# Kernel tuning notes

Hardware: AMD Instinct MI355X
Metric: run time of the kernel (lower is better)

## Reference

```python
"""Hybrid bidirectional encoder trunk, DEPTH consecutive layers.

Per layer (pre-RMSNorm, plain residual adds):
  x = x + 1/2 * SwiGLU_1(RMSNorm(x))            # macaron half-step FFN before mixing
  x = x + Mixer_l(RMSNorm(x))                  # token mixing
  x = x + 1/2 * SwiGLU_2(RMSNorm(x))            # macaron half-step FFN after mixing
Even layers: Mixer = one combined q/k/v projection whose columns are split between
  A: LongNet-style mixture of dilated sliding windows (8 heads; every head evaluates the
     (128,1), (512,4), (2048,16) patterns, combined by softmax denominators), and
  B: banded grouped-query attention, +-128 tokens, learned per-head sink logit (8 q heads / 2 kv heads);
  both use symmetric ALiBi; head outputs concatenated into one output projection.
Odd layers: Mixer = C: 2-D neighbourhood attention over the (ROWS x GRID_W) token grid,
  min(8,ROWS) x 16 clamped window, learned per-head 2-D relative position bias (16 heads).
Final RMSNorm.
Input x: (BATCH, SEQ, D_MODEL) float32; output: (BATCH, SEQ, D_MODEL).
"""
import math
import jax, jax.numpy as jnp
from jax import lax

D_MODEL = 2048
BATCH = 4
SEQ = 2048
DEPTH = 4

HEAD_DIM = 128
D_FF = 5632
MACARON_WEIGHT = 0.5
RMS_EPS = 1e-6
NEG_INF = -1e30

A_HEADS = 8
A_PATTERNS = ((128, 1), (512, 4), (2048, 16))
A_BLOCK = 64
B_HEADS = 8
B_KV_HEADS = 2
B_HALF_WINDOW = 128
B_BLOCK = 128
C_HEADS = 16
GRID_W = 64
C_KR_MAX = 8
C_KC = 16
C_QR_MAX = 8
C_QC = 16

AB_WIDTH = (A_HEADS + B_HEADS) * HEAD_DIM
AB_IN = 3 * A_HEADS * HEAD_DIM + B_HEADS * HEAD_DIM + 2 * B_KV_HEADS * HEAD_DIM
C_WIDTH = C_HEADS * HEAD_DIM
C_IN = 3 * C_WIDTH
N_EVEN = (DEPTH + 1) // 2
N_ODD = DEPTH // 2


def _rmsnorm(x, g):
    x32 = x.astype(jnp.float32)
    y = x32 * lax.rsqrt(jnp.mean(x32 * x32, axis=-1, keepdims=True) + RMS_EPS)
    return (y * g.astype(jnp.float32)).astype(x.dtype)


def _swiglu(h, w_gate, w_up, w_down):
    return (jax.nn.silu(h @ w_gate) * (h @ w_up)) @ w_down


def _alibi_slopes(n):
    return 2.0 ** (-8.0 * jnp.arange(1, n + 1, dtype=jnp.float32) / n)


def _banded_attention(q, k, v, half_window, block, slopes, dist_scale, sink=None):
    '''Bidirectional banded attention with symmetric ALiBi.
    q: (..., Hkv, G, L, Dh); k, v: (..., Hkv, L, Dh); slopes: (Hkv, G); sink: (Hkv, G) or None.
    Query l attends to keys l' with |l - l'| <= half_window, bias -slope * dist_scale * |l - l'|.
    Returns output (..., Hkv, G, L, Dh) and log softmax denominator (..., Hkv, G, L) in float32.'''
    L, dh = q.shape[-2], q.shape[-1]
    nb = L // block
    kw = block + 2 * half_window
    pad = [(0, 0)] * (k.ndim - 2) + [(half_window, half_window), (0, 0)]
    kp = jnp.pad(k, pad)
    vp = jnp.pad(v, pad)
    kidx = jnp.arange(nb)[:, None] * block + jnp.arange(kw)[None, :]
    kb = jnp.take(kp, kidx, axis=-2)
    vb = jnp.take(vp, kidx, axis=-2)
    qb = q.reshape(q.shape[:-2] + (nb, block, dh))
    s = jnp.einsum('...hgnqd,...hnkd->...hgnqk', qb, kb).astype(jnp.float32) * (dh ** -0.5)
    qpos = jnp.arange(L).reshape(nb, block)
    kpos = kidx - half_window
    dist = jnp.abs(qpos[:, :, None] - kpos[:, None, :])
    valid = (dist <= half_window) & (kpos >= 0)[:, None, :] & (kpos < L)[:, None, :]
    bias = -slopes[:, :, None, None, None] * (dist * dist_scale).astype(jnp.float32)
    s = jnp.where(valid, s + bias, NEG_INF)
    m = jnp.max(s, axis=-1)
    if sink is not None:
        sink32 = sink.astype(jnp.float32)[:, :, None, None]
        m = jnp.maximum(m, sink32)
    p = jnp.exp(s - m[..., None])
    denom = jnp.sum(p, axis=-1)
    if sink is not None:
        denom = denom + jnp.exp(sink32 - m)
    o = jnp.einsum('...hgnqk,...hnkd->...hgnqd', (p / denom[..., None]).astype(v.dtype), vb)
    lse = m + jnp.log(denom)
    return o.reshape(q.shape), lse.reshape(q.shape[:-1])


def _dilated_mixture(q, k, v, slopes):
    B, S, H, dh = q.shape
    outs, lses = [], []
    for window, r in A_PATTERNS:
        L = S // r
        def to_res(t):
            return t.reshape(B, L, r, H, dh).transpose(0, 2, 3, 1, 4)
        o, lse = _banded_attention(to_res(q)[:, :, :, None], to_res(k), to_res(v),
                                   window // (2 * r), math.gcd(L, A_BLOCK), slopes[:, None], r)
        outs.append(o[:, :, :, 0].transpose(0, 3, 1, 2, 4).reshape(B, S, H, dh))
        lses.append(lse[:, :, :, 0].transpose(0, 3, 1, 2).reshape(B, S, H))
    w = jax.nn.softmax(jnp.stack(lses), axis=0)
    out = jnp.sum(w[..., None] * jnp.stack(outs).astype(jnp.float32), axis=0)
    return out.astype(q.dtype)


def _windowed_gqa_sink(q, k, v, sink):
    B, S, hq, dh = q.shape
    grp = hq // B_KV_HEADS
    qg = q.reshape(B, S, B_KV_HEADS, grp, dh).transpose(0, 2, 3, 1, 4)
    kt = k.transpose(0, 2, 1, 3)
    vt = v.transpose(0, 2, 1, 3)
    slopes = _alibi_slopes(hq).reshape(B_KV_HEADS, grp)
    o, _ = _banded_attention(qg, kt, vt, B_HALF_WINDOW, B_BLOCK, slopes, 1,
                             sink.reshape(B_KV_HEADS, grp))
    return o.transpose(0, 3, 1, 2, 4).reshape(B, S, hq, dh)


def _neighbourhood_attention(q, k, v, rpb):
    B, S, H, dh = q.shape
    rows = S // GRID_W
    kr = min(C_KR_MAX, rows)
    qr = math.gcd(rows, C_QR_MAX)
    span_r = min(rows, kr + qr - 1)
    span_c = min(GRID_W, C_KC + C_QC - 1)
    nrb, ncb = rows // qr, GRID_W // C_QC
    qrow = jnp.arange(rows)
    qcol = jnp.arange(GRID_W)
    row_start = jnp.clip(qrow - kr // 2, 0, rows - kr)
    col_start = jnp.clip(qcol - C_KC // 2, 0, GRID_W - C_KC)
    rb_start = jnp.clip(jnp.arange(nrb) * qr - kr // 2, 0, rows - span_r)
    cb_start = jnp.clip(jnp.arange(ncb) * C_QC - C_KC // 2, 0, GRID_W - span_c)
    kr_idx = rb_start[:, None] + jnp.arange(span_r)[None, :]
    kc_idx = cb_start[:, None] + jnp.arange(span_c)[None, :]

    def gather_kv(t):
        g = jnp.take(t.reshape(B, rows, GRID_W, H, dh), kr_idx, axis=1)
        g = jnp.take(g, kc_idx, axis=3)
        return g.transpose(0, 5, 1, 3, 2, 4, 6).reshape(B, H, nrb, ncb, span_r * span_c, dh)

    kb = gather_kv(k)
    vb = gather_kv(v)
    qb = q.reshape(B, nrb, qr, ncb, C_QC, H, dh).transpose(0, 5, 1, 3, 2, 4, 6)
    qb = qb.reshape(B, H, nrb, ncb, qr * C_QC, dh)
    s = jnp.einsum('bhnmqd,bhnmkd->bhnmqk', qb, kb).astype(jnp.float32) * (dh ** -0.5)

    kr_b = kr_idx[:, None, :]
    rs = row_start.reshape(nrb, qr)[:, :, None]
    in_r = (kr_b >= rs) & (kr_b < rs + kr)
    dr = kr_b - qrow.reshape(nrb, qr)[:, :, None]
    kc_b = kc_idx[:, None, :]
    cs = col_start.reshape(ncb, C_QC)[:, :, None]
    in_c = (kc_b >= cs) & (kc_b < cs + C_KC)
    dc = kc_b - qcol.reshape(ncb, C_QC)[:, :, None]
    ri = jnp.clip(dr + C_KR_MAX - 1, 0, 2 * C_KR_MAX - 2)
    ci = jnp.clip(dc + C_KC - 1, 0, 2 * C_KC - 2)
    bias = rpb.astype(jnp.float32)[:, ri[:, :, :, None, None, None], ci[None, None, None]]
    mask = in_r[:, :, :, None, None, None] & in_c[None, None, None]
    bias = jnp.where(mask[None], bias, NEG_INF)
    bias = bias.transpose(0, 1, 4, 2, 5, 3, 6).reshape(H, nrb, ncb, qr * C_QC, span_r * span_c)
    p = jax.nn.softmax(s + bias[None], axis=-1)
    o = jnp.einsum('bhnmqk,bhnmkd->bhnmqd', p.astype(v.dtype), vb)
    o = o.reshape(B, H, nrb, ncb, qr, C_QC, dh).transpose(0, 2, 4, 3, 5, 1, 6)
    return o.reshape(B, S, H, dh)


def _mixer_ab(h, w_in, w_out, sink):
    B, S, _ = h.shape
    da, db, dkv = A_HEADS * HEAD_DIM, B_HEADS * HEAD_DIM, B_KV_HEADS * HEAD_DIM
    proj = h @ w_in
    qa, ka, va, qb, kb, vb = jnp.split(
        proj, [da, 2 * da, 3 * da, 3 * da + db, 3 * da + db + dkv], axis=-1)
    heads_a = lambda t: t.reshape(B, S, A_HEADS, HEAD_DIM)
    oa = _dilated_mixture(heads_a(qa), heads_a(ka), heads_a(va), _alibi_slopes(A_HEADS))
    ob = _windowed_gqa_sink(qb.reshape(B, S, B_HEADS, HEAD_DIM),
                            kb.reshape(B, S, B_KV_HEADS, HEAD_DIM),
                            vb.reshape(B, S, B_KV_HEADS, HEAD_DIM), sink)
    o = jnp.concatenate([oa.reshape(B, S, da), ob.reshape(B, S, db)], axis=-1)
    return o @ w_out


def _mixer_c(h, w_in, w_out, rpb):
    B, S, _ = h.shape
    q, k, v = jnp.split(h @ w_in, 3, axis=-1)
    heads = lambda t: t.reshape(B, S, C_HEADS, HEAD_DIM)
    o = _neighbourhood_attention(heads(q), heads(k), heads(v), rpb)
    return o.reshape(B, S, C_WIDTH) @ w_out


def setup_inputs(seed: int = 0) -> dict:
    key = jax.random.key(seed)
    ks = jax.random.split(key, 14)
    f32 = jnp.float32
    D, F = D_MODEL, D_FF
    nrm = lambda k, shape: jax.random.normal(k, shape, f32)
    return {
        'x': nrm(ks[0], (BATCH, SEQ, D)),
        'ffn_norm': 1.0 + 0.02 * nrm(ks[1], (DEPTH, 2, D)),
        'ffn_w_gate': nrm(ks[2], (DEPTH, 2, D, F)) * D ** -0.5,
        'ffn_w_up': nrm(ks[3], (DEPTH, 2, D, F)) * D ** -0.5,
        'ffn_w_down': nrm(ks[4], (DEPTH, 2, F, D)) * F ** -0.5,
        'mix_norm': 1.0 + 0.02 * nrm(ks[5], (DEPTH, D)),
        'ab_w_in': nrm(ks[6], (N_EVEN, D, AB_IN)) * D ** -0.5,
        'ab_w_out': nrm(ks[7], (N_EVEN, AB_WIDTH, D)) * AB_WIDTH ** -0.5,
        'ab_sink': 0.5 * nrm(ks[8], (N_EVEN, B_HEADS)),
        'c_w_in': nrm(ks[9], (N_ODD, D, C_IN)) * D ** -0.5,
        'c_w_out': nrm(ks[10], (N_ODD, C_WIDTH, D)) * C_WIDTH ** -0.5,
        'c_rpb': 0.1 * nrm(ks[11], (N_ODD, C_HEADS, 2 * C_KR_MAX - 1, 2 * C_KC - 1)),
        'final_norm': 1.0 + 0.02 * nrm(ks[12], (D,)),
    }


def reference(x, ffn_norm, ffn_w_gate, ffn_w_up, ffn_w_down, mix_norm, ab_w_in, ab_w_out,
              ab_sink, c_w_in, c_w_out, c_rpb, final_norm):
    for layer in range(DEPTH):
        h = _rmsnorm(x, ffn_norm[layer, 0])
        x = x + MACARON_WEIGHT * _swiglu(h, ffn_w_gate[layer, 0], ffn_w_up[layer, 0], ffn_w_down[layer, 0])
        h = _rmsnorm(x, mix_norm[layer])
        i = layer // 2
        if layer % 2 == 0:
            x = x + _mixer_ab(h, ab_w_in[i], ab_w_out[i], ab_sink[i])
        else:
            x = x + _mixer_c(h, c_w_in[i], c_w_out[i], c_rpb[i])
        h = _rmsnorm(x, ffn_norm[layer, 1])
        x = x + MACARON_WEIGHT * _swiglu(h, ffn_w_gate[layer, 1], ffn_w_up[layer, 1], ffn_w_down[layer, 1])
    return _rmsnorm(x, final_norm)
```

## Files before the change

kernel.hip:

```cpp
#include <hip/hip_runtime.h>
#include <cstdio>
#include <cstdint>

#ifndef PROBE_ABL
#define PROBE_ABL 0
#endif
#ifndef RESID_F16
#define RESID_F16 1
#endif

namespace pg8 {
#define PG8_LAS __attribute__((address_space(3)))
typedef unsigned short bf16_t;
typedef short bf16x8 __attribute__((ext_vector_type(8)));
typedef _Float16 f16x8 __attribute__((ext_vector_type(8)));
typedef _Float16 f16x4 __attribute__((ext_vector_type(4)));
typedef float f32x4 __attribute__((ext_vector_type(4)));
typedef unsigned u32x4 __attribute__((ext_vector_type(4)));
constexpr int BM = 256, BK = 64, HALF = 128, HTB = HALF * BK * 2  , STAGE_BYTES = 8 * HTB, NXCD = 8, WGM = 8;

__host__ __device__ __forceinline__ int lds_byte(int r, int c) { const int st = (r >> 4) * 2 + (c >> 5), rr = r & 15, cc = c & 31, ob = rr * 64 + cc * 2; return st * 1024 + (ob ^ (((ob >> 9) & 1) << 5)); }
__host__ __device__ __forceinline__ void stage_rc(int b, int& R, int& C) { const int st = b / 1024, sb = b % 1024, swz = sb ^ (((sb >> 9) & 1) << 5); R = (st >> 1) * 16 + swz / 64; C = (st & 1) * 32 + (swz % 64) / 2; }
__host__ __device__ __forceinline__ int perm32(int rho) { const int n = rho >> 4, i = rho & 15; return 8 * (i >> 2) + 4 * n + (i & 3); }

// ... 28 lines not shown
    gssq_t* a = (gssq_t*)ssq + row0;
    asm volatile("global_load_dwordx2 %0, %1, off" : "=v"(p.v[0][0]) : "v"(a));
    asm volatile("global_load_dwordx2 %0, %1, off offset:128" : "=v"(p.v[0][1]) : "v"(a));
    asm volatile("global_load_dwordx2 %0, %1, off offset:256" : "=v"(p.v[0][2]) : "v"(a));
    asm volatile("global_load_dwordx2 %0, %1, off offset:384" : "=v"(p.v[0][3]) : "v"(a));
    asm volatile("global_load_dwordx2 %0, %1, off offset:1024" : "=v"(p.v[1][0]) : "v"(a));
    asm volatile("global_load_dwordx2 %0, %1, off offset:1152" : "=v"(p.v[1][1]) : "v"(a));
    asm volatile("global_load_dwordx2 %0, %1, off offset:1280" : "=v"(p.v[1][2]) : "v"(a));
    asm volatile("global_load_dwordx2 %0, %1, off offset:1408" : "=v"(p.v[1][3]) : "v"(a));
}
__device__ __forceinline__ void pre_ssq_wait(PreSsq& p) {
    asm volatile("s_waitcnt vmcnt(16)" : "+v"(p.v[0][0]), "+v"(p.v[0][1]), "+v"(p.v[0][2]), "+v"(p.v[0][3]), "+v"(p.v[1][0]), "+v"(p.v[1][1]), "+v"(p.v[1][2]), "+v"(p.v[1][3]) :: "memory");
}
__device__ __forceinline__ void rows_rstd(const PreSsq& p, float (&rs)[2][4]) {
#pragma unroll
    for (int ai = 0; ai < 2; ++ai)
#pragma unroll
        for (int m = 0; m < 4; ++m) rs[ai][m] = __builtin_amdgcn_rsqf(ssq_val(p.v[ai][m]) * (1.0f / 2048.0f) + 1e-6f);
}
typedef __attribute__((address_space(1))) u32x4 gu32x4;
struct EpiBf16 {
    static constexpr bool PERM = true, AFTER_DRAIN = false, HAS_INIT = false, HAS_PRE = true;
    typedef PreSsq Pre;
    bf16_t* O; int ldc; const ssq_t* ssq;
    __device__ __forceinline__ void pre_issue(Pre& p, const Unit& u, int wr, int wc, int fr, int fq) const { pre_ssq_issue(p, ssq, u.pm * BM + wr * 64 + fr); }
    __device__ __forceinline__ void pre_wait(Pre& p) const { pre_ssq_wait(p); }
    __device__ __forceinline__ void operator()(const f32x4 (&acc)[2][2][4][2], const Unit& u, int wr, int wc, int fr, int fq, const Pre& pre) const {
        const int row0 = u.pm * BM + wr * 64 + fr; const int col0 = u.pn * BM + wc * 32 + 8 * fq;
        float rsv[2][4]; rows_rstd(pre, rsv);
#pragma unroll
        for (int ai = 0; ai < 2; ++ai)
#pragma unroll
            for (int m = 0; m < 4; ++m) { const int row = row0 + ai * HALF + m * 16; const float rs = rsv[ai][m]; bf16_t* rowp = O + (size_t)row * ldc + col0;
#pragma unroll
                for (int bj = 0; bj < 2; ++bj) { const f32x4 v0 = acc[ai][bj][m][0] * rs, v1 = acc[ai][bj][m][1] * rs;
                    u32x4 w; w.x = cvt_pk_bf16(v0[0], v0[1]); w.y = cvt_pk_bf16(v0[2], v0[3]); w.z = cvt_pk_bf16(v1[0], v1[1]); w.w = cvt_pk_bf16(v1[2], v1[3]);
                    *(gu32x4*)(rowp + bj * HALF) = w; } }
    }
};
struct EpiSwiglu {
    static constexpr bool PERM = true, AFTER_DRAIN = false, HAS_INIT = false, HAS_PRE = true;
    typedef PreSsq Pre;
    bf16_t* O; int ldc; const ssq_t* ssq;
    __device__ __forceinline__ void pre_issue(Pre& p, const Unit& u, int wr, int wc, int fr, int fq) const { pre_ssq_issue(p, ssq, u.pm * BM + wr * 64 + fr); }
    __device__ __forceinline__ void pre_wait(Pre& p) const { pre_ssq_wait(p); }
    __device__ __forceinline__ void operator()(const f32x4 (&acc)[2][2][4][2], const Unit& u, int wr, int wc, int fr, int fq, const Pre& pre) const {
        const int row0 = u.pm * BM + wr * 64 + fr; const int col0 = u.pn * HALF + wc * 32 + 8 * fq;
        float rsv[2][4]; rows_rstd(pre, rsv);
#pragma unroll
        for (int ai = 0; ai < 2; ++ai)
#pragma unroll
            for (int m = 0; m < 4; ++m) { const int row = row0 + ai * HALF + m * 16; const float rs = rsv[ai][m]; bf16_t* rowp = O + (size_t)row * ldc + col0;
                float r[8];
#pragma unroll
                for (int n = 0; n < 2; ++n)
#pragma unroll
                    for (int j = 0; j < 4; ++j) { const float g = acc[ai][0][m][n][j] * rs, up = acc[ai][1][m][n][j] * rs;
                        r[n * 4 + j] = g * __builtin_amdgcn_rcpf(1.0f + __expf(-g)) * up; }
                u32x4 w; w.x = cvt_pk_bf16(r[0], r[1]); w.y = cvt_pk_bf16(r[2], r[3]); w.z = cvt_pk_bf16(r[4], r[5]); w.w = cvt_pk_bf16(r[6], r[7]);
                *(gu32x4*)rowp = w; }
    }
};
struct EpiResidH {
    static constexpr bool PERM = true, AFTER_DRAIN = false, HAS_INIT = false, HAS_PRE = true;
    struct Pre { f16x8 t[2][2]; };
    const bf16_t* xin; int ldc; float scale; bf16_t* xb; ssq_t* ssq_out;
    __device__ __forceinline__ unsigned lane_off(const Unit& u, int wr, int wc, int fr, int fq) const { return (unsigned)(((u.pm * BM + wr * 64 + fr) * ldc + u.pn * BM + wc * 32 + 8 * fq) * 2); }
    __device__ __forceinline__ void issue_batch(f16x8 (&t)[2][2], unsigned voff, int ai, int mp) const {
        const char* xr = (const char*)xin; asm volatile("" : "+s"(xr));
#pragma unroll
        for (int mm = 0; mm < 2; ++mm) { const char* sb = xr + (size_t)((ai * HALF + (2 * mp + mm) * 16) * ldc) * 2;
            asm volatile("global_load_dwordx4 %0, %1, %2" : "=v"(t[mm][0]) : "v"(voff), "s"(sb));
            asm volatile("global_load_dwordx4 %0, %1, %2 offset:256" : "=v"(t[mm][1]) : "v"(voff), "s"(sb)); }
    }
    __device__ __forceinline__ void pre_issue(Pre& p, const Unit& u, int wr, int wc, int fr, int fq) const { issue_batch(p.t, lane_off(u, wr, wc, fr, fq), 0, 0); }
    __device__ __forceinline__ void pre_wait(Pre& p) const { asm volatile("s_waitcnt vmcnt(16)" : "+v"(p.t[0][0]), "+v"(p.t[0][1]), "+v"(p.t[1][0]), "+v"(p.t[1][1]) :: "memory"); }
    __device__ __forceinline__ void batch(f32x4 (&acc)[2][2][4][2], const f16x8 (&t)[2][2], int ai, int mp, int row0, int col0, int fq, ssq_t (&olds)[8], float sc, bf16_t* xb, ssq_t* ssq_out) const {
        typedef __attribute__((address_space(1))) f16x8 gf16x8;
#pragma unroll
        for (int mm = 0; mm < 2; ++mm) { const int m = 2 * mp + mm, row = row0 + ai * HALF + m * 16; const size_t off = (size_t)row * ldc + col0; float s = 0.f;
#pragma unroll
            for (int bj = 0; bj < 2; ++bj) { const f16x8 b8 = t[mm][bj];
                const f32x4 y0 = __builtin_convertvector(__builtin_shufflevector(b8, b8, 0, 1, 2, 3), f32x4) + acc[ai][bj][m][0] * sc, y1 = __builtin_convertvector(__builtin_shufflevector(b8, b8, 4, 5, 6, 7), f32x4) + acc[ai][bj][m][1] * sc;
                const f16x4 h0 = __builtin_convertvector(y0, f16x4), h1 = __builtin_convertvector(y1, f16x4);
                *(gf16x8*)(xb + off + bj * HALF) = __builtin_shufflevector(h0, h1, 0, 1, 2, 3, 4, 5, 6, 7);
                const f32x4 z0 = __builtin_convertvector(h0, f32x4), z1 = __builtin_convertvector(h1, f32x4);
                s += ((z0[0] * z0[0] + z0[1] * z0[1]) + (z0[2] * z0[2] + z0[3] * z0[3])) + ((z1[0] * z1[0] + z1[1] * z1[1]) + (z1[2] * z1[2] + z1[3] * z1[3])); }
            { const int ln_ = lane_id_here(); s += xor_shfl(s, 16, ln_); s += xor_shfl(s, 32, ln_); }
            olds[ai * 4 + m] = 0;
            if (fq == 0) olds[ai * 4 + m] = __hip_atomic_fetch_add((__attribute__((address_space(1))) ssq_t*)(ssq_out + row), ssq_fix(s), __ATOMIC_RELAXED, __HIP_MEMORY_SCOPE_AGENT); }
    }
#define EPI_WAITB(n, t) asm volatile("s_waitcnt vmcnt(" #n ")" : "+v"(t[0][0]), "+v"(t[0][1]), "+v"(t[1][0]), "+v"(t[1][1]) :: "memory")
    __device__ __forceinline__ void operator()(f32x4 (&acc)[2][2][4][2], const Unit& u, int wr, int wc, int fr, int fq, const Pre& pre) const {
        const int row0 = u.pm * BM + wr * 64 + fr, col0 = u.pn * BM + wc * 32 + 8 * fq;
        const unsigned voff = lane_off(u, wr, wc, fr, fq);
        f16x8 t1[2][2], t2[2][2], t3[2][2];
        issue_batch(t1, voff, 0, 1); issue_batch(t2, voff, 1, 0); issue_batch(t3, voff, 1, 1);
        ssq_t olds[8];
        float sc = scale; bf16_t* xo = xb; ssq_t* so = ssq_out; asm volatile("" : "+s"(sc), "+s"(xo), "+s"(so));
        batch(acc, pre.t, 0, 0, row0, col0, fq, olds, sc, xo, so);
        EPI_WAITB(12, t1);
        batch(acc, t1, 0, 1, row0, col0, fq, olds, sc, xo, so);
        EPI_WAITB(12, t2);
        batch(acc, t2, 1, 0, row0, col0, fq, olds, sc, xo, so);
        EPI_WAITB(12, t3);
        batch(acc, t3, 1, 1, row0, col0, fq, olds, sc, xo, so);
#pragma unroll
        for (int i = 0; i < 8; ++i) asm volatile("" :: "v"(olds[i]));
    }
#undef EPI_WAITB
};

template <class Epi, class Sched, bool ALIGN_EPI = false, bool SP2 = false, int ABL = 0  , bool F16 = false  >
__device__ __forceinline__ void gemm_phase(PG8_LAS unsigned char* lds, const Gemm g, const Sched& S, const Epi& E, int tid_in) {
    int tid_ = tid_in; asm volatile("" : "+v"(tid_));
    const int tid = tid_, wid = __builtin_amdgcn_readfirstlane(tid >> 6), lane = tid & 63, wr = wid >> 2, wc = wid & 3, fr = lane & 15, fq = lane >> 4;
    const int K = g.K, nt = K / BK;
    unsigned voffA[2], voffB[2];
#pragma unroll
    for (int i = 0; i < 2; ++i) { const int R = 8 * (wid + 8 * i) + (lane >> 3), C = (((lane & 7) ^ ((R >> 1) & 7)) << 3); const int Rb = Epi::PERM ? ((R & ~31) + perm32(R & 31)) : R;
        voffA[i] = (unsigned)(R * K + C) * 2u; voffB[i] = (unsigned)(Rb * K + C) * 2u; }
    const unsigned kstep = (unsigned)(BK * 2);
    const unsigned hstep = (unsigned)HALF * (unsigned)K * 2u;
    const unsigned tstep = 2u * hstep;
    const __amdgpu_buffer_rsrc_t rA = __builtin_amdgcn_make_buffer_rsrc((void*)g.A, 0, 0x7ffffff0, 0x00020000), rB = __builtin_amdgcn_make_buffer_rsrc((void*)g.Bt, 0, 0x7ffffff0, 0x00020000);
    const unsigned ldsw = (unsigned)wid * 1024u;
    const int arow = wr * 64 + fr, brow = wc * 32 + fr;
    const int aoff0 = arow * 128 + ((fq ^ ((arow >> 1) & 7)) << 4), aoff1 = aoff0 ^ 64, boff0 = brow * 128 + ((fq ^ ((brow >> 1) & 7)) << 4), boff1 = boff0 ^ 64;
#define PG8_SA(b, h) (((b) * 2 + (h)) * HTB)
#define PG8_SB(b, h) ((4 + (b) * 2 + (h)) * HTB)
#define PG8_STAGE(bufoff, rsrc, goff, voff) do { if (ABL != 2) _Pragma("unroll") for (int _i = 0; _i < 2; ++_i) \
        __builtin_amdgcn_raw_ptr_buffer_load_lds(rsrc, (PG8_LAS void*)(lds + (bufoff) + ldsw + _i * 8192), 16, (voff)[_i], (int)(goff), 0, 0); } while (0)
#define PG8_LDA(dst, b, h) do { if (ABL != 3) _Pragma("unroll") for (int m = 0; m < 4; ++m) { dst[m][0] = *(const PG8_LAS bf16x8*)(lds + PG8_SA(b, h) + aoff0 + m * 2048); dst[m][1] = *(const PG8_LAS bf16x8*)(lds + PG8_SA(b, h) + aoff1 + m * 2048); } } while (0)
#define PG8_LDB(dst, b, h) do { if (ABL != 3) _Pragma("unroll") for (int n = 0; n < 2; ++n) { dst[n][0] = *(const PG8_LAS bf16x8*)(lds + PG8_SB(b, h) + boff0 + n * 2048); dst[n][1] = *(const PG8_LAS bf16x8*)(lds + PG8_SB(b, h) + boff1 + n * 2048); } } while (0)
#define PG8_MMA(ai, bj, At, Bt) do { __builtin_amdgcn_s_setprio(1); _Pragma("unroll") for (int m = 0; m < 4; ++m) _Pragma("unroll") for (int n = 0; n < 2; ++n) _Pragma("unroll") for (int k = 0; k < 2; ++k) { \
        if (ABL == 5) { if (((m & 1) == 0)) acc32[((ai) * 2 + (bj)) * 2 + (m >> 1)] = __builtin_amdgcn_mfma_f32_32x32x16_bf16(Bt[n][k], At[m][k], acc32[((ai) * 2 + (bj)) * 2 + (m >> 1)], 0, 0, 0); else asm volatile("" :: "v"(Bt[n][k]), "v"(At[m][k])); } \
        else if (ABL != 1) { if (F16) acc[ai][bj][m][n] = __builtin_amdgcn_mfma_f32_16x16x32_f16(__builtin_bit_cast(f16x8, Bt[n][k]), __builtin_bit_cast(f16x8, At[m][k]), acc[ai][bj][m][n], 0, 0, 0); \
            else acc[ai][bj][m][n] = __builtin_amdgcn_mfma_f32_16x16x32_bf16(Bt[n][k], At[m][k], acc[ai][bj][m][n], 0, 0, 0); } else asm volatile("" :: "v"(Bt[n][k]), "v"(At[m][k])); } __builtin_amdgcn_s_setprio(0); } while (0)
#define PG8_WAIT_V(n) asm volatile("s_waitcnt vmcnt(" #n ")" ::: "memory")
#define PG8_WAIT_L(n) asm volatile("s_waitcnt lgkmcnt(" #n ")" ::: "memory")
#define PG8_BAR __builtin_amdgcn_s_barrier()
#define PG8_SCHED __builtin_amdgcn_sched_barrier(0)
    Unit cur, nxt; int ui = 0;
    if (!S.next(0, cur)) return;
    f32x4 acc[2][2][4][2];
    if constexpr (Epi::HAS_INIT) E.init(acc, cur, wr, wc, fr, fq);
    else {
#pragma unroll
    for (int a = 0; a < 2; ++a)
#pragma unroll
        for (int b = 0; b < 2; ++b)
#pragma unroll
            for (int m = 0; m < 4; ++m)
#pragma unroll
                for (int n = 0; n < 2; ++n) acc[a][b][m][n] = (f32x4){0.f, 0.f, 0.f, 0.f};
    }
    bf16x8 At[4][2], B0[2][2], B1[2][2];
    typename Epi::Pre pre = {};
    typedef float f32x16_t __attribute__((ext_vector_type(16))); f32x16_t acc32[8];
    if (ABL == 5) { _Pragma("unroll") for (int i = 0; i < 8; ++i) _Pragma("unroll") for (int r = 0; r < 16; ++r) acc32[i][r] = 0.f; }
    if (ABL == 3) { _Pragma("unroll") for (int m = 0; m < 4; ++m) _Pragma("unroll") for (int k = 0; k < 2; ++k) At[m][k] = (bf16x8){1, 2, 3, 4, 5, 6, 7, 8}; _Pragma("unroll") for (int n = 0; n < 2; ++n) _Pragma("unroll") for (int k = 0; k < 2; ++k) { B0[n][k] = (bf16x8){8, 7, 6, 5, 4, 3, 2, 1}; B1[n][k] = (bf16x8){1, 1, 2, 2, 3, 3, 4, 4}; } }
    unsigned cA = (unsigned)cur.pm * tstep, cB = (unsigned)cur.pn * tstep;
    S.a_ready(cur);
    if constexpr (SP2) {
        PG8_STAGE(PG8_SB(0, 0), rB, cB, voffB); PG8_STAGE(PG8_SB(0, 1), rB, cB + hstep, voffB); PG8_STAGE(PG8_SA(0, 0), rA, cA, voffA); PG8_STAGE(PG8_SA(0, 1), rA, cA + hstep, voffA);
        if (wr == 1) PG8_BAR;
        PG8_WAIT_V(2); PG8_BAR;
        PG8_STAGE(PG8_SB(1, 0), rB, cB + kstep, voffB); PG8_STAGE(PG8_SA(1, 0), rA, cA + kstep, voffA); PG8_STAGE(PG8_SB(1, 1), rB, cB + hstep + kstep, voffB);
        PG8_WAIT_V(6); PG8_BAR;
    } else {
        PG8_STAGE(PG8_SB(0, 0), rB, cB, voffB); PG8_STAGE(PG8_SA(0, 0), rA, cA, voffA); PG8_STAGE(PG8_SB(0, 1), rB, cB + hstep, voffB); PG8_STAGE(PG8_SA(0, 1), rA, cA + hstep, voffA);
        if (wr == 1) PG8_BAR;
        PG8_WAIT_V(4); PG8_BAR;
        PG8_STAGE(PG8_SB(1, 0), rB, cB + kstep, voffB); PG8_STAGE(PG8_SA(1, 0), rA, cA + kstep, voffA); PG8_STAGE(PG8_SB(1, 1), rB, cB + hstep + kstep, voffB);
        PG8_WAIT_V(6); PG8_BAR;
    }
    for (;;) {
        const bool has_next = S.next(ui + 1, nxt);
        const unsigned nA = has_next ? (unsigned)nxt.pm * tstep : cA, nB = has_next ? (unsigned)nxt.pn * tstep : cB;
        for (int t = 0; t < nt; t += 2) {
            const bool last = (t == nt - 2);
            const unsigned a1 = cA + (unsigned)(t + 1) * kstep;
            const unsigned a2 = last ? nA : cA + (unsigned)(t + 2) * kstep, b2 = last ? nB : cB + (unsigned)(t + 2) * kstep;
            const unsigned a3 = a2 + kstep, b3 = b2 + kstep;
            if (last && has_next) S.a_ready(nxt);
            if constexpr (Epi::HAS_PRE) { if (last) E.pre_issue(pre, cur, wr, wc, fr, fq); }
            if constexpr (SP2) {
            PG8_LDB(B0, 0, 0); PG8_LDB(B1, 0, 1); PG8_SCHED; PG8_LDA(At, 0, 0); PG8_STAGE(PG8_SA(1, 1), rA, a1 + hstep, voffA);
            PG8_WAIT_V(8); PG8_WAIT_L(0); PG8_BAR; PG8_MMA(0, 0, At, B0); PG8_MMA(0, 1, At, B1); PG8_BAR; PG8_SCHED;
            PG8_LDA(At, 0, 1); PG8_STAGE(PG8_SB(0, 0), rB, b2, voffB); PG8_STAGE(PG8_SB(0, 1), rB, b2 + hstep, voffB); PG8_STAGE(PG8_SA(0, 0), rA, a2, voffA);
            PG8_WAIT_V(8); PG8_WAIT_L(0); PG8_BAR; PG8_MMA(1, 0, At, B0); PG8_MMA(1, 1, At, B1); PG8_BAR; PG8_SCHED;
            PG8_LDB(B0, 1, 0); PG8_LDB(B1, 1, 1); PG8_SCHED; PG8_LDA(At, 1, 0); PG8_STAGE(PG8_SA(0, 1), rA, a2 + hstep, voffA);
            PG8_WAIT_V(8); PG8_WAIT_L(0); PG8_BAR; PG8_MMA(0, 0, At, B0); PG8_MMA(0, 1, At, B1); PG8_BAR; PG8_SCHED;
            PG8_LDA(At, 1, 1); PG8_STAGE(PG8_SB(1, 0), rB, b3, voffB); PG8_STAGE(PG8_SB(1, 1), rB, b3 + hstep, voffB); PG8_STAGE(PG8_SA(1, 0), rA, a3, voffA);
            PG8_WAIT_V(8); PG8_WAIT_L(0); PG8_BAR; PG8_MMA(1, 0, At, B0); PG8_MMA(1, 1, At, B1); PG8_BAR; PG8_SCHED;
            } else {
            PG8_LDB(B0, 0, 0); PG8_SCHED; PG8_LDA(At, 0, 0); PG8_STAGE(PG8_SA(1, 1), rA, a1 + hstep, voffA);
            PG8_WAIT_L(8); PG8_BAR; PG8_WAIT_L(0); PG8_MMA(0, 0, At, B0); PG8_BAR; PG8_SCHED;
            PG8_LDB(B1, 0, 1); PG8_STAGE(PG8_SB(0, 0), rB, b2, voffB);
            PG8_BAR; PG8_WAIT_L(0); PG8_MMA(0, 1, At, B1); PG8_BAR;
            PG8_LDA(At, 0, 1); PG8_STAGE(PG8_SA(0, 0), rA, a2, voffA);
            PG8_BAR; PG8_WAIT_L(0); PG8_MMA(1, 0, At, B0); PG8_BAR; PG8_SCHED;
            PG8_STAGE(PG8_SB(0, 1), rB, b2 + hstep, voffB);
            PG8_WAIT_V(6); PG8_BAR; PG8_MMA(1, 1, At, B1); PG8_BAR;
            PG8_LDB(B0, 1, 0); PG8_SCHED; PG8_LDA(At, 1, 0); PG8_STAGE(PG8_SA(0, 1), rA, a2 + hstep, voffA);
            PG8_WAIT_L(8); PG8_BAR; PG8_WAIT_L(0); PG8_MMA(0, 0, At, B0); PG8_BAR; PG8_SCHED;
            PG8_LDB(B1, 1, 1); PG8_STAGE(PG8_SB(1, 0), rB, b3, voffB);
            PG8_BAR; PG8_WAIT_L(0); PG8_MMA(0, 1, At, B1); PG8_BAR;
            PG8_LDA(At, 1, 1); PG8_STAGE(PG8_SA(1, 0), rA, a3, voffA);
            PG8_BAR; PG8_WAIT_L(0); PG8_MMA(1, 0, At, B0); PG8_BAR; PG8_SCHED;
            PG8_STAGE(PG8_SB(1, 1), rB, b3 + hstep, voffB);
            PG8_WAIT_V(6); PG8_BAR; PG8_MMA(1, 1, At, B1); PG8_BAR;
            }
        }
        if constexpr (ALIGN_EPI) { if (wr == 0) PG8_BAR; }
        if constexpr (!Epi::AFTER_DRAIN) { if constexpr (Epi::HAS_PRE) { E.pre_wait(pre); E(acc, cur, wr, wc, fr, fq, pre); } else E(acc, cur, wr, wc, fr, fq); S.done(cur); }
        if (!has_next) break;
        if constexpr (Epi::HAS_INIT) E.init(acc, nxt, wr, wc, fr, fq);
        else {
#pragma unroll
        for (int a = 0; a < 2; ++a)
#pragma unroll
            for (int b = 0; b < 2; ++b)
#pragma unroll
                for (int m = 0; m < 4; ++m)
#pragma unroll
                    for (int n = 0; n < 2; ++n) acc[a][b][m][n] = (f32x4){0.f, 0.f, 0.f, 0.f};
        }
        cur = nxt; cA = nA; cB = nB; ++ui;
        if constexpr (ALIGN_EPI) { if (wr == 1) PG8_BAR; }
    }
    PG8_WAIT_V(0);
    if constexpr (!ALIGN_EPI) { if (wr == 0) PG8_BAR; }
    PG8_BAR;
    if constexpr (Epi::AFTER_DRAIN) { E.fused(acc, cur, wr, wc, fr, fq, lds, wid, lane); S.done(cur); }
    if (ABL == 5) { _Pragma("unroll") for (int i = 0; i < 8; ++i) asm volatile("" :: "v"(acc32[i])); }
#undef PG8_SA
#undef PG8_SB
#undef PG8_STAGE
#undef PG8_LDA
#undef PG8_LDB
#undef PG8_MMA
#undef PG8_WAIT_V
#undef PG8_WAIT_L
#undef PG8_BAR
#undef PG8_SCHED
}
}

constexpr int NWAVES = 8;
constexpr int D = 2048, BATCH = 4, SEQ = 2048, DEPTH = 4, HD = 128, FF = 5632;
constexpr int M = BATCH * SEQ;
constexpr int AB_IN = 4608, C_IN = 6144;
constexpr float RMS_EPS = 1e-6f;
constexpr float QK_SCALE = 0.08838834764831845f;

constexpr size_t MiB = 1u << 20;
constexpr size_t WS_CTL = 0, CTL_ZERO_BYTES = 1 * MiB;
constexpr size_t SZ_WGU = (size_t)2 * FF * D * 2, SZ_WD = (size_t)D * FF * 2, SZ_WABIN = (size_t)AB_IN * D * 2, SZ_WOUT = (size_t)D * D * 2, SZ_WCIN = (size_t)C_IN * D * 2;
constexpr size_t WS_WGU = 2 * MiB;
constexpr size_t WS_WD = WS_WGU + 8 * SZ_WGU;
constexpr size_t WS_WABIN = WS_WD + 8 * SZ_WD;
constexpr size_t WS_WABOUT = WS_WABIN + 2 * SZ_WABIN;
constexpr size_t WS_WCIN = WS_WABOUT + 2 * SZ_WOUT;
constexpr size_t WS_WCOUT = WS_WCIN + 2 * SZ_WCIN;
constexpr size_t WS_H = WS_WCOUT + 2 * SZ_WOUT;
constexpr size_t WS_U = WS_H + (size_t)M * D * 2;
constexpr size_t WS_QKV = WS_U + (size_t)M * FF * 2;
constexpr size_t WS_O = WS_QKV + (size_t)M * C_IN * 2;
constexpr size_t WS_PART = WS_O + (size_t)M * D * 2;
constexpr size_t WS_LSE = WS_PART + (size_t)3 * M * 1024 * 4;
constexpr size_t WS_END = WS_LSE + (size_t)3 * M * 8 * 4;
constexpr int CW_BAR = 4096;
constexpr size_t WS_SSQ = 65536;
constexpr size_t WS_SB = 917504;
static_assert(WS_SB >= WS_SSQ + (size_t)13 * 8192 * 8 && WS_SB + 128 * 17 * 32 <= CTL_ZERO_BYTES, "token-barrier counters inside the memset region");
#ifndef NSTREAMS
#define NSTREAMS 2
#endif
constexpr int NSTREAM = NSTREAMS, MH = M / NSTREAM;
// ... 221 lines not shown
        s = wave_sum(s);
        s = 0.f;
#pragma unroll
        for (int j = 0; j < 8; ++j) { const h4_t hq = __builtin_convertvector(v[j], h4_t); ((GAS h4_t*)(XB + (size_t)m * D) + lane)[64 * j] = hq; const f32x4 y = __builtin_convertvector(hq, f32x4); s += (y.x * y.x + y.y * y.y) + (y.z * y.z + y.w * y.w); }
        s = wave_sum(s);
        if (lane == 0) ssq0[m] = pg8::ssq_fix(s);
    }
}
__device__ __forceinline__ void final_norm_h_phase(const Frame& F, const bf16* xb, float* out, const float* g, const pg8::ssq_t* ssq, const int stream) {
    const int gw = F.bid * NWAVES + F.wave, NGW = F.G * NWAVES;
    int lane = F.lane; asm volatile("" : "+v"(lane));
    for (int m = stream * MH + gw; m < (stream + 1) * MH; m += NGW) {
        const GAS h4_t* xr = (const GAS h4_t*)(xb + (size_t)m * D) + lane; GAS f32x4* orow = (GAS f32x4*)(out + (size_t)m * D) + lane; const GAS f32x4* gr = (const GAS f32x4*)g + lane;
        const float rstd = 1.0f / sqrtf(pg8::ssq_val(((const GAS pg8::ssq_t*)ssq)[m + (lane & 0)]) * (1.f / D) + RMS_EPS);
        h4_t xv[8]; f32x4 gv[8];
#pragma unroll
        for (int j = 0; j < 8; ++j) { xv[j] = xr[64 * j]; gv[j] = gr[64 * j]; }
#pragma unroll
        for (int j = 0; j < 8; ++j) orow[64 * j] = __builtin_convertvector(xv[j], f32x4) * rstd * gv[j];
    }
}
namespace att {
using bf16x8 = __attribute__((ext_vector_type(8))) short;
using s16x4  = __attribute__((ext_vector_type(4))) short;
using f32x16 = __attribute__((ext_vector_type(16))) float;
using u32x4  = __attribute__((ext_vector_type(4))) unsigned;
constexpr float LOG2E = 1.4426950408889634f;
constexpr float CSC = 0.08838834764831845f * LOG2E;
constexpr float THR_L2 = 4.0f * LOG2E;
#define ATT_KSWZ(row, colB) ((row) * 256 + ((colB) ^ (((row) & 7) << 4)))
__device__ __forceinline__ constexpr int crowc(int r) { return (r & 3) + 8 * (r >> 2); }
__device__ __forceinline__ unsigned cvtpk(float lo, float hi) { unsigned r; asm volatile("v_cvt_pk_bf16_f32 %0, %1, %2" : "=v"(r) : "v"(lo), "v"(hi)); return r; }
__device__ __forceinline__ int swap23(int k) { return (k & ~0xC) | ((k & 4) << 1) | ((k & 8) >> 1); }
__device__ __forceinline__ int v_rd_base(int lane) { return ((lane & 3) << 3) | (((lane >> 2) & 3) << 6) | (((lane >> 4) & 1) << 5) | (((lane >> 5) & 1) << 8); }
constexpr int v_rd_off(int d0, int ks, int half) { return d0 * 512 + ks * 4096 + half * 2048; }
template <int OFF> __device__ __forceinline__ s16x4 tr_read(int vb) { s16x4 r; asm volatile("ds_read_b64_tr_b16 %0, %1 offset:%2" : "=&v"(r) : "v"(vb), "i"(OFF) : "memory"); return r; }
template <int D0> __device__ __forceinline__ void pv_one(f32x16& od, int vb, bf16x8 pa0, bf16x8 pa1) {
    const s16x4 l0 = tr_read<v_rd_off(D0, 0, 0)>(vb), h0 = tr_read<v_rd_off(D0, 0, 1)>(vb), l1 = tr_read<v_rd_off(D0, 1, 0)>(vb), h1 = tr_read<v_rd_off(D0, 1, 1)>(vb);
    asm volatile("s_waitcnt lgkmcnt(0)" ::: "memory"); __builtin_amdgcn_sched_barrier(0);
#define ATT_PK(L, H) (bf16x8){L[0], L[1], L[2], L[3], H[0], H[1], H[2], H[3]}
    od = __builtin_amdgcn_mfma_f32_32x32x16_bf16(pa0, ATT_PK(l0, h0), od, 0, 0, 0);
    od = __builtin_amdgcn_mfma_f32_32x32x16_bf16(pa1, ATT_PK(l1, h1), od, 0, 0, 0);
#undef ATT_PK
}
constexpr int ATT_SCR_OFF = 132096;
constexpr int ATT_RPB_OFF = 136192;
constexpr int RPB_PAD = 8, RPB_FLOATS = 640;
static_assert(ATT_RPB_OFF + 4 * RPB_FLOATS * 4 <= LDS_BYTES && ATT_SCR_OFF >= MISC_OFF + 128, "attention LDS map");

template <int MODE>
__device__ __forceinline__ void attn_mfma(const Frame& F, const bf16* QKV, const int ld, bf16* O, float* part, float* lsebuf, const float* extra, const int stream, const int vc) {
    int lane = F.lane; asm volatile("" : "+v"(lane));
    const int wid = F.wave, pair = wid >> 1, w2 = wid & 1, r32 = lane & 31, hi = lane >> 5;
    LAS unsigned char* const pbase = F.lds + RING_OFF + pair * 32768;
    LAS float* const scr = (LAS float*)(F.lds + ATT_SCR_OFF + wid * 512);
    LAS float* const rpbt = (LAS float*)(F.lds + ATT_RPB_OFF + pair * (RPB_FLOATS * 4));
    constexpr int NT = (MODE == 0) ? 6 : (MODE == 1) ? 10 : 11;
    constexpr int NUNITS = ((MODE == 0) ? 3072 : (MODE == 1) ? 1024 : 2048) / NSTREAM;
    constexpr int HW = (MODE == 0) ? 64 : 128;
    const int vb0 = (int)(uintptr_t)(pbase + 8192) + v_rd_base(lane);
    for (int g = vc; g < NUNITS / 4; g += F.G) {
        const int u = g * 4 + pair;
        int b, h, qcol, kcol, vcol, shift = 0, jres = 0, l0 = 0, L = SEQ, pat = 0, rbase = 0, c0 = 0, qr0 = 0, qc0 = 0;
        if (MODE == 0) { const int blk = u & 31, rest = u >> 5; pat = rest % 3; const int bh = rest / 3; h = bh & 7; b = (BATCH / NSTREAM) * stream + (bh >> 3); shift = 2 * pat; L = SEQ >> shift;
            const int nbs = 5 - shift; jres = blk >> nbs; l0 = 64 * (blk & ((1 << nbs) - 1)); qcol = h * HD; kcol = 1024 + h * HD; vcol = 2048 + h * HD; }
        else if (MODE == 1) { const int blk = u & 31, bh = u >> 5; h = bh & 7; b = (BATCH / NSTREAM) * stream + (bh >> 3); l0 = 64 * blk; qcol = 3072 + h * HD; kcol = 4096 + (h >> 2) * HD; vcol = 4352 + (h >> 2) * HD; }
        else { const int cc = u & 3, ii = (u >> 2) & 7, bh = u >> 5; h = bh & 15; b = (BATCH / NSTREAM) * stream + (bh >> 4); qr0 = 4 * ii; qc0 = 16 * cc; rbase = qr0 - 4; rbase = rbase < 0 ? 0 : (rbase > 21 ? 21 : rbase);
            c0 = (cc == 0) ? 0 : (cc == 1) ? 8 : (cc == 2) ? 24 : 32; qcol = h * HD; kcol = 2048 + h * HD; vcol = 4096 + h * HD; }
        const bf16* const Qb = QKV + (size_t)b * SEQ * ld;
        int lq = 0, qrow = 0, qcl = 0, sq;
        if (MODE == 2) { qrow = qr0 + 2 * w2 + (r32 >> 4); qcl = qc0 + (r32 & 15); sq = qrow * 64 + qcl; }
        else { lq = l0 + 32 * w2 + r32; sq = (lq << shift) + jres; }
        bf16x8 qr[8];
        { const bf16* qp = Qb + (size_t)sq * ld + qcol + hi * 8;
#pragma unroll
          for (int d0 = 0; d0 < 8; ++d0) qr[d0] = *(const bf16x8*)(qp + d0 * 16); }
        float slopeL2 = 0.f; int rs = 0, cs = 0;
        __builtin_amdgcn_s_barrier();
        if (MODE != 2) slopeL2 = exp2f(-(float)(h + 1)) * (float)(1 << shift) * LOG2E;
        else { rs = qrow - 4; rs = rs < 0 ? 0 : (rs > 24 ? 24 : rs); cs = qcl - 8; cs = cs < 0 ? 0 : (cs > 48 ? 48 : cs);
#pragma unroll
            for (int k = 0; k < 4; ++k) { const int i = lane + 64 * w2 + 128 * k; if (i < 15 * 31) rpbt[RPB_PAD + i] = extra[h * 15 * 31 + i] * LOG2E; } }
        const int krow = 16 * w2 + (lane >> 4);
        const int kch = lane & 15;
        const int vst = 8 * w2 + (lane >> 5), vq = lane & 31;
#define ATT_KEYTOK(jj, t) ((MODE == 2) ? ((rbase + (t)) * 64 + c0 + (jj)) : ({ int lk_ = l0 - HW + 32 * (t) + (jj); lk_ = lk_ < 0 ? 0 : (lk_ > L - 1 ? L - 1 : lk_); (lk_ << shift) + jres; }))
#define ATT_STAGE(t) do { LAS unsigned char* const bb_ = pbase + ((t) & 1) * 16384; \
        _Pragma("unroll") for (int i_ = 0; i_ < 4; ++i_) { const int row_ = krow + 4 * i_; const int tok_ = ATT_KEYTOK(row_, t); \
            __builtin_amdgcn_global_load_lds((const unsigned*)(Qb + (size_t)tok_ * ld + kcol + ((kch ^ (row_ & 7)) << 3)), (LAS unsigned*)(bb_ + (w2 * 4 + i_) * 1024), 16, 0, 0); } \
        _Pragma("unroll") for (int i_ = 0; i_ < 4; ++i_) { const int st_ = vst + 2 * i_; const int kk_ = (st_ >> 2) * 8 + (vq >> 2); const int tok_ = ATT_KEYTOK(swap23(kk_), t); \
            __builtin_amdgcn_global_load_lds((const unsigned*)(Qb + (size_t)tok_ * ld + vcol + (st_ & 3) * 32 + (vq & 3) * 8), (LAS unsigned*)(bb_ + 8192 + (w2 * 4 + i_) * 1024), 16, 0, 0); } } while (0)
        float m_reg = -1e30f, l_reg = 0.f;
        f32x16 o[4];
#pragma unroll
        for (int d = 0; d < 4; ++d)
#pragma unroll
            for (int r = 0; r < 16; ++r) o[d][r] = 0.f;
        asm volatile("s_waitcnt lgkmcnt(0)" ::: "memory"); __builtin_amdgcn_s_barrier();
        ATT_STAGE(0);
        for (int t = 0; t < NT; ++t) {
            asm volatile("s_waitcnt vmcnt(0)" ::: "memory"); __builtin_amdgcn_s_barrier(); asm volatile("" ::: "memory");
            if (t + 1 < NT) ATT_STAGE(t + 1);
            bool need = true;
            if (MODE == 0) need = (w2 == 0) ? (t < 5) : (t > 0);
            else if (MODE == 1) need = (w2 == 0) ? (t < 9) : (t > 0);
            else { const int kr = rbase + t, ra = qr0 + 2 * w2; int rsA = ra - 4; rsA = rsA < 0 ? 0 : (rsA > 24 ? 24 : rsA); int rsB = ra - 3; rsB = rsB < 0 ? 0 : (rsB > 24 ? 24 : rsB); need = (kr >= rsA) && (kr < rsB + 8); }
            if (!need) continue;
            LAS unsigned char* const Kb = pbase + (t & 1) * 16384;
            f32x16 p0;
#pragma unroll
            for (int r = 0; r < 16; ++r) p0[r] = 0.f;
#pragma unroll
            for (int d0 = 0; d0 < 8; ++d0) { const int cb = (d0 * 16 + hi * 8) * 2;
                const bf16x8 kf = *(const LAS bf16x8*)(Kb + ATT_KSWZ(r32, cb));
                p0 = __builtin_amdgcn_mfma_f32_32x32x16_bf16(kf, qr[d0], p0, 0, 0, 0); }
            if (MODE != 2) {
                const int kb_i = l0 - HW + 32 * t + 4 * hi;
                const float fb = (float)(kb_i - lq);
#pragma unroll
                for (int r = 0; r < 16; ++r) { const float fd = fb + (float)crowc(r); const bool ok = (fabsf(fd) <= (float)HW) && ((unsigned)(kb_i + crowc(r)) < (unsigned)L);
                    p0[r] = ok ? fmaf(p0[r], CSC, -slopeL2 * fabsf(fd)) : -INFINITY; }
            } else {
                int rs_ = qrow - 4; rs_ = rs_ < 0 ? 0 : (rs_ > 24 ? 24 : rs_); int cs_ = qcl - 8; cs_ = cs_ < 0 ? 0 : (cs_ > 48 ? 48 : cs_);
                const int kr = rbase + t; const bool inr = (unsigned)(kr - rs_) < 8u;
                const int kcb = c0 + 4 * hi;
                const LAS float* bp = rpbt + RPB_PAD + (kr - qrow + 7) * 31 + (kcb - qcl + 15);
#pragma unroll
                for (int r = 0; r < 16; ++r) { const bool ok = inr && ((unsigned)(kcb + crowc(r) - cs_) < 16u);
                    p0[r] = ok ? fmaf(p0[r], CSC, bp[crowc(r)]) : -INFINITY; }
            }
            float pmax = p0[0];
#pragma unroll
            for (int r = 1; r < 16; ++r) pmax = fmaxf(pmax, p0[r]);
            { auto rr = __builtin_amdgcn_permlane32_swap(__float_as_uint(pmax), __float_as_uint(pmax), false, false); pmax = fmaxf(__uint_as_float(rr[0]), __uint_as_float(rr[1])); }
            float alpha = 1.f;
            if (!__all(pmax - m_reg <= THR_L2)) { const float mn = fmaxf(m_reg, pmax); alpha = __builtin_amdgcn_exp2f(m_reg - mn); m_reg = mn; }
            float ps = 0.f;
#pragma unroll
            for (int r = 0; r < 16; ++r) { p0[r] = __builtin_amdgcn_exp2f(p0[r] - m_reg); ps += p0[r]; }
            { auto rr = __builtin_amdgcn_permlane32_swap(__float_as_uint(ps), __float_as_uint(ps), false, false); ps = __uint_as_float(rr[0]) + __uint_as_float(rr[1]); }
            l_reg = l_reg * alpha + ps;
            bf16x8 pa0, pa1;
#define ATT_PK4(P, BASE, OUT) do { unsigned a0 = cvtpk(P[BASE + 0], P[BASE + 1]), a1 = cvtpk(P[BASE + 2], P[BASE + 3]); \
        unsigned b0 = cvtpk(P[BASE + 4], P[BASE + 5]), b1 = cvtpk(P[BASE + 6], P[BASE + 7]); \
        auto r0 = __builtin_amdgcn_permlane32_swap(a0, b0, false, false); auto r1 = __builtin_amdgcn_permlane32_swap(a1, b1, false, false); \
        u32x4 w = {r0[0], r1[0], r0[1], r1[1]}; OUT = *reinterpret_cast<bf16x8*>(&w); } while (0)
            ATT_PK4(p0, 0, pa0); ATT_PK4(p0, 8, pa1);
#undef ATT_PK4
            if (__any(alpha < 1.f)) { if (hi == 0) scr[r32] = alpha; asm volatile("s_waitcnt lgkmcnt(0)" ::: "memory");
#pragma unroll
                for (int r = 0; r < 16; ++r) { const float a = scr[crowc(r) + 4 * hi];
#pragma unroll
                    for (int d = 0; d < 4; ++d) o[d][r] *= a; } }
            const int vb = vb0 + (t & 1) * 16384;
            pv_one<0>(o[0], vb, pa0, pa1); pv_one<1>(o[1], vb, pa0, pa1); pv_one<2>(o[2], vb, pa0, pa1); pv_one<3>(o[3], vb, pa0, pa1);
        }
        float fin;
        if (MODE == 1) { const float sk = extra[h] * LOG2E; const float mf = fmaxf(m_reg, sk); const float a = __builtin_amdgcn_exp2f(m_reg - mf); const float lf = l_reg * a + __builtin_amdgcn_exp2f(sk - mf); fin = a / lf; }
        else fin = 1.0f / l_reg;
        asm volatile("s_waitcnt lgkmcnt(0)" ::: "memory");
        if (hi == 0) scr[r32] = fin;
        asm volatile("s_waitcnt lgkmcnt(0)" ::: "memory");
        if (MODE == 0 && hi == 0) lsebuf[((size_t)pat * M + (size_t)b * SEQ + sq) * 8 + h] = m_reg + __log2f(l_reg);
#pragma unroll
        for (int r = 0; r < 16; ++r) { const int qi = crowc(r) + 4 * hi; const float f = scr[qi];
            int sqi; if (MODE == 2) sqi = (qr0 + 2 * w2 + (qi >> 4)) * 64 + qc0 + (qi & 15); else sqi = ((l0 + 32 * w2 + qi) << shift) + jres;
            const size_t tokq = (size_t)b * SEQ + sqi;
            if (MODE == 0) { _Float16* op = (_Float16*)part + ((size_t)pat * M + tokq) * 1024 + h * HD + r32;
#pragma unroll
                for (int d = 0; d < 4; ++d) op[32 * d] = (_Float16)(o[d][r] * f); }
            else { bf16* op = O + tokq * D + ((MODE == 1) ? 1024 : 0) + h * HD + r32;
#pragma unroll
                for (int d = 0; d < 4; ++d) op[32 * d] = (bf16)f2bf(o[d][r] * f); } }
#undef ATT_STAGE
#undef ATT_KEYTOK
    }
    asm volatile("s_waitcnt vmcnt(0) lgkmcnt(0)" ::: "memory"); __builtin_amdgcn_s_barrier();
}
__device__ __forceinline__ void attn_combine(const Frame& F, const float* part, const float* lsebuf, bf16* O, const int stream) {
    int lane = F.lane; asm volatile("" : "+v"(lane));
    const int gw = F.bid * NWAVES + F.wave, NGW = F.G * NWAVES;
    for (int it = gw; it < MH * 8; it += NGW) {
// ... 96 lines not shown
```

Baseline: 5.452 ms.

## Vectorize SwiGLU epilogue, zero accumulators via MFMA, share K/V tiles in banded GQA

Rewrites the SwiGLU epilogue to use packed float2 math with exp2 and folds the row rstd scale into one product, so the rstd is applied to gate and up together. Accumulator zeroing in the GEMM now goes through a zero-input MFMA instead of VALU moves. In banded GQA mode (MODE 1) the work mapping changes so all wave pairs process the four q heads that share one kv head. They then share a single LDS K/V ring, each wave staging one row instead of four. The 2-D neighbourhood bias loads are hoisted into a register array before masking. The work remapping risks subtle indexing errors and more LDS contention in exchange for fewer global loads.

```diff
diff --git a/kernel.hip b/kernel.hip
--- a/kernel.hip
+++ b/kernel.hip
@@ -104,11 +104,18 @@
 #pragma unroll
             for (int m = 0; m < 4; ++m) { const int row = row0 + ai * HALF + m * 16; const float rs = rsv[ai][m]; bf16_t* rowp = O + (size_t)row * ldc + col0;
                 float r[8];
+                typedef float f32x2 __attribute__((ext_vector_type(2)));
+                const f32x2 rsq2 = {rs * rs, rs * rs}, nrs2 = {rs * -1.4426950408889634f, rs * -1.4426950408889634f};
 #pragma unroll
                 for (int n = 0; n < 2; ++n)
 #pragma unroll
-                    for (int j = 0; j < 4; ++j) { const float g = acc[ai][0][m][n][j] * rs, up = acc[ai][1][m][n][j] * rs;
-                        r[n * 4 + j] = g * __builtin_amdgcn_rcpf(1.0f + __expf(-g)) * up; }
+                    for (int jp = 0; jp < 2; ++jp) { const f32x4 vg = acc[ai][0][m][n], vu = acc[ai][1][m][n];
+                        const f32x2 ag = jp ? __builtin_shufflevector(vg, vg, 2, 3) : __builtin_shufflevector(vg, vg, 0, 1), au = jp ? __builtin_shufflevector(vu, vu, 2, 3) : __builtin_shufflevector(vu, vu, 0, 1);
+                        const f32x2 x = ag * nrs2;
+                        f32x2 d = {__builtin_amdgcn_exp2f(x.x), __builtin_amdgcn_exp2f(x.y)}; d = d + 1.0f;
+                        const f32x2 rc = {__builtin_amdgcn_rcpf(d.x), __builtin_amdgcn_rcpf(d.y)};
+                        const f32x2 o = (ag * au) * (rc * rsq2);
+                        r[n * 4 + 2 * jp] = o.x; r[n * 4 + 2 * jp + 1] = o.y; }
                 u32x4 w; w.x = cvt_pk_bf16(r[0], r[1]); w.y = cvt_pk_bf16(r[2], r[3]); w.z = cvt_pk_bf16(r[4], r[5]); w.w = cvt_pk_bf16(r[6], r[7]);
                 *(gu32x4*)rowp = w; }
     }
@@ -198,6 +205,7 @@
     f32x4 acc[2][2][4][2];
     if constexpr (Epi::HAS_INIT) E.init(acc, cur, wr, wc, fr, fq);
     else {
+    bf16x8 z8 = {0, 0, 0, 0, 0, 0, 0, 0};
 #pragma unroll
     for (int a = 0; a < 2; ++a)
 #pragma unroll
@@ -205,7 +213,7 @@
 #pragma unroll
             for (int m = 0; m < 4; ++m)
 #pragma unroll
-                for (int n = 0; n < 2; ++n) acc[a][b][m][n] = (f32x4){0.f, 0.f, 0.f, 0.f};
+                for (int n = 0; n < 2; ++n) { asm volatile("" : "+v"(z8)); acc[a][b][m][n] = __builtin_amdgcn_mfma_f32_16x16x32_bf16(z8, z8, (f32x4){0.f, 0.f, 0.f, 0.f}, 0, 0, 0); }
     }
     bf16x8 At[4][2], B0[2][2], B1[2][2];
     typename Epi::Pre pre = {};
@@ -270,6 +278,7 @@
         if (!has_next) break;
         if constexpr (Epi::HAS_INIT) E.init(acc, nxt, wr, wc, fr, fq);
         else {
+        bf16x8 z8 = {0, 0, 0, 0, 0, 0, 0, 0}; asm volatile("" : "+v"(z8));
 #pragma unroll
         for (int a = 0; a < 2; ++a)
 #pragma unroll
@@ -277,7 +286,8 @@
 #pragma unroll
                 for (int m = 0; m < 4; ++m)
 #pragma unroll
-                    for (int n = 0; n < 2; ++n) acc[a][b][m][n] = (f32x4){0.f, 0.f, 0.f, 0.f};
+                    for (int n = 0; n < 2; ++n) { asm volatile("" : "+v"(z8));
+                        acc[a][b][m][n] = __builtin_amdgcn_mfma_f32_16x16x32_bf16(z8, z8, (f32x4){0.f, 0.f, 0.f, 0.f}, 0, 0, 0); }
         }
         cur = nxt; cA = nA; cB = nB; ++ui;
         if constexpr (ALIGN_EPI) { if (wr == 1) PG8_BAR; }
@@ -605,7 +615,7 @@
 __device__ __forceinline__ void attn_mfma(const Frame& F, const bf16* QKV, const int ld, bf16* O, float* part, float* lsebuf, const float* extra, const int stream, const int vc) {
     int lane = F.lane; asm volatile("" : "+v"(lane));
     const int wid = F.wave, pair = wid >> 1, w2 = wid & 1, r32 = lane & 31, hi = lane >> 5;
-    LAS unsigned char* const pbase = F.lds + RING_OFF + pair * 32768;
+    LAS unsigned char* const pbase = F.lds + RING_OFF + ((MODE == 1) ? 0 : pair * 32768);
     LAS float* const scr = (LAS float*)(F.lds + ATT_SCR_OFF + wid * 512);
     LAS float* const rpbt = (LAS float*)(F.lds + ATT_RPB_OFF + pair * (RPB_FLOATS * 4));
     constexpr int NT = (MODE == 0) ? 6 : (MODE == 1) ? 10 : 11;
@@ -617,7 +627,7 @@
         int b, h, qcol, kcol, vcol, shift = 0, jres = 0, l0 = 0, L = SEQ, pat = 0, rbase = 0, c0 = 0, qr0 = 0, qc0 = 0;
         if (MODE == 0) { const int blk = u & 31, rest = u >> 5; pat = rest % 3; const int bh = rest / 3; h = bh & 7; b = (BATCH / NSTREAM) * stream + (bh >> 3); shift = 2 * pat; L = SEQ >> shift;
             const int nbs = 5 - shift; jres = blk >> nbs; l0 = 64 * (blk & ((1 << nbs) - 1)); qcol = h * HD; kcol = 1024 + h * HD; vcol = 2048 + h * HD; }
-        else if (MODE == 1) { const int blk = u & 31, bh = u >> 5; h = bh & 7; b = (BATCH / NSTREAM) * stream + (bh >> 3); l0 = 64 * blk; qcol = 3072 + h * HD; kcol = 4096 + (h >> 2) * HD; vcol = 4352 + (h >> 2) * HD; }
+        else if (MODE == 1) { const int blk = g & 31, bk = g >> 5; h = 4 * (bk & 1) + pair; b = (BATCH / NSTREAM) * stream + (bk >> 1); l0 = 64 * blk; qcol = 3072 + h * HD; kcol = 4096 + (h >> 2) * HD; vcol = 4352 + (h >> 2) * HD; }
         else { const int cc = u & 3, ii = (u >> 2) & 7, bh = u >> 5; h = bh & 15; b = (BATCH / NSTREAM) * stream + (bh >> 4); qr0 = 4 * ii; qc0 = 16 * cc; rbase = qr0 - 4; rbase = rbase < 0 ? 0 : (rbase > 21 ? 21 : rbase);
             c0 = (cc == 0) ? 0 : (cc == 1) ? 8 : (cc == 2) ? 24 : 32; qcol = h * HD; kcol = 2048 + h * HD; vcol = 4096 + h * HD; }
         const bf16* const Qb = QKV + (size_t)b * SEQ * ld;
@@ -639,10 +649,15 @@
         const int vst = 8 * w2 + (lane >> 5), vq = lane & 31;
 #define ATT_KEYTOK(jj, t) ((MODE == 2) ? ((rbase + (t)) * 64 + c0 + (jj)) : ({ int lk_ = l0 - HW + 32 * (t) + (jj); lk_ = lk_ < 0 ? 0 : (lk_ > L - 1 ? L - 1 : lk_); (lk_ << shift) + jres; }))
 #define ATT_STAGE(t) do { LAS unsigned char* const bb_ = pbase + ((t) & 1) * 16384; \
+        if (MODE == 1) { const int row_ = 4 * wid + (lane >> 4); const int tok_ = ATT_KEYTOK(row_, t);                                 \
+            __builtin_amdgcn_global_load_lds((const unsigned*)(Qb + (size_t)tok_ * ld + kcol + ((kch ^ (row_ & 7)) << 3)), (LAS unsigned*)(bb_ + wid * 1024), 16, 0, 0); \
+            const int st_ = 2 * wid + (lane >> 5); const int kk_ = (st_ >> 2) * 8 + (vq >> 2); const int tokv_ = ATT_KEYTOK(swap23(kk_), t); \
+            __builtin_amdgcn_global_load_lds((const unsigned*)(Qb + (size_t)tokv_ * ld + vcol + (st_ & 3) * 32 + (vq & 3) * 8), (LAS unsigned*)(bb_ + 8192 + wid * 1024), 16, 0, 0); } \
+        else { \
         _Pragma("unroll") for (int i_ = 0; i_ < 4; ++i_) { const int row_ = krow + 4 * i_; const int tok_ = ATT_KEYTOK(row_, t); \
             __builtin_amdgcn_global_load_lds((const unsigned*)(Qb + (size_t)tok_ * ld + kcol + ((kch ^ (row_ & 7)) << 3)), (LAS unsigned*)(bb_ + (w2 * 4 + i_) * 1024), 16, 0, 0); } \
         _Pragma("unroll") for (int i_ = 0; i_ < 4; ++i_) { const int st_ = vst + 2 * i_; const int kk_ = (st_ >> 2) * 8 + (vq >> 2); const int tok_ = ATT_KEYTOK(swap23(kk_), t); \
-            __builtin_amdgcn_global_load_lds((const unsigned*)(Qb + (size_t)tok_ * ld + vcol + (st_ & 3) * 32 + (vq & 3) * 8), (LAS unsigned*)(bb_ + 8192 + (w2 * 4 + i_) * 1024), 16, 0, 0); } } while (0)
+            __builtin_amdgcn_global_load_lds((const unsigned*)(Qb + (size_t)tok_ * ld + vcol + (st_ & 3) * 32 + (vq & 3) * 8), (LAS unsigned*)(bb_ + 8192 + (w2 * 4 + i_) * 1024), 16, 0, 0); } } } while (0)
         float m_reg = -1e30f, l_reg = 0.f;
         f32x16 o[4];
 #pragma unroll
@@ -678,9 +693,12 @@
                 const int kr = rbase + t; const bool inr = (unsigned)(kr - rs_) < 8u;
                 const int kcb = c0 + 4 * hi;
                 const LAS float* bp = rpbt + RPB_PAD + (kr - qrow + 7) * 31 + (kcb - qcl + 15);
+                float bv[16];
+#pragma unroll
+                for (int r = 0; r < 16; ++r) bv[r] = bp[crowc(r)];
 #pragma unroll
                 for (int r = 0; r < 16; ++r) { const bool ok = inr && ((unsigned)(kcb + crowc(r) - cs_) < 16u);
-                    p0[r] = ok ? fmaf(p0[r], CSC, bp[crowc(r)]) : -INFINITY; }
+                    p0[r] = ok ? fmaf(p0[r], CSC, bv[r]) : -INFINITY; }
             }
             float pmax = p0[0];
 #pragma unroll
```

Measured after the change: 5.397 ms, median of 2. Within noise of the previous version (-1.0%).
